# Kernel tuning notes

Measured on AMD Instinct MI355X. Metric: run time of the kernel, lower is better.

Reference implementation:

```python
import jax, jax.numpy as jnp
from jax import lax
import numpy as np

D_MODEL = 1024
BATCH = 2
SEQ = 16384
DEPTH = 4

MEM_LEN = 256
MIX_WIDTH = D_MODEL
D_FF = ((8 * D_MODEL // 3 + 255) // 256) * 256
XATTN_HEADS = 4
XATTN_HEAD_DIM = D_MODEL // XATTN_HEADS
POOL_WINDOWS = (2, 4, 8, 16)
POOL_GROUPS = 4
POOL_WIDTH = MIX_WIDTH // 2
POOL_GROUP_DIM = POOL_WIDTH // POOL_GROUPS
SGU_WIDTH = MIX_WIDTH // 2
SGU_HEADS = 4
SGU_CHUNK = 128
EVEN_IN = POOL_WIDTH + 2 * SGU_WIDTH
RWKV_WIDTH = MIX_WIDTH // 2
RWKV_HEAD_DIM = 64
RWKV_HEADS = RWKV_WIDTH // RWKV_HEAD_DIM
DECAY_RANK = 64
A_RANK = 64
GATE_RANK = 128
RWKV_IN = 3 * RWKV_WIDTH + DECAY_RANK + A_RANK + GATE_RANK
RWKV_GN_EPS = 64e-5
LRU_WIDTH = MIX_WIDTH // 2
LRU_BLOCKS = 8
LRU_BLOCK_DIM = LRU_WIDTH // LRU_BLOCKS
LRU_C = 8.0
CONV_WIDTH = 4
ODD_IN = RWKV_IN + 2 * LRU_WIDTH

N_EVEN = (DEPTH + 1) // 2
N_ODD = DEPTH // 2
LN_EPS = 1e-5
DEEPNORM_ALPHA = (2 * DEPTH) ** 0.25
DEEPNORM_BETA = (8 * DEPTH) ** -0.25
MACARON_WEIGHT = 0.5


def layer_norm(x, g, b, eps=LN_EPS):
    xf = x.astype(jnp.float32)
    mu = jnp.mean(xf, -1, keepdims=True)
    var = jnp.mean(jnp.square(xf - mu), -1, keepdims=True)
    return ((xf - mu) * lax.rsqrt(var + eps)).astype(x.dtype) * g + b


def shift_right(y):
    return jnp.pad(y[:, :-1], ((0, 0), (1, 0), (0, 0)))


def swiglu_ffn(x, w_in, w_out):
    gate, up = jnp.split(x @ w_in, 2, axis=-1)
    return (jax.nn.silu(gate) * up) @ w_out


def multiscale_pool(xa, pool_w, pool_scale):
    B, S, _ = xa.shape
    xg = xa.reshape(B, S, POOL_GROUPS, POOL_GROUP_DIM)
    csum = jnp.cumsum(xg.astype(jnp.float32), axis=1)
    pos = jnp.arange(1, S + 1, dtype=jnp.float32)[None, :, None]
    means = []
    for g, win in enumerate(POOL_WINDOWS):
        c = csum[:, :, g]
        lagged = jnp.pad(c[:, :-win], ((0, 0), (win, 0), (0, 0)))
        means.append((c - lagged) / jnp.minimum(pos, win))
    pooled = jnp.stack(means, axis=2).astype(xa.dtype) - xg
    y = jnp.einsum('bsgc,gcd->bsgd', pooled, pool_w).reshape(B, S, POOL_WIDTH)
    return y * pool_scale


def spatial_gating(u, v, ln_g, ln_b, w_s, b_s):
    B, S, W = v.shape
    v = layer_norm(v, ln_g, ln_b)
    vc = v.reshape(B, S // SGU_CHUNK, SGU_CHUNK, SGU_HEADS, W // SGU_HEADS)
    ws = jnp.tril(w_s)
    mixed = jnp.einsum('hts,bnshd->bnthd', ws, vc) + b_s.T[None, None, :, :, None]
    return u * mixed.reshape(B, S, W)


def even_mixer(x, w_in, w_out, pool_w, pool_scale, sgu_ln_g, sgu_ln_b, sgu_w, sgu_b):
    h = x @ w_in
    xa, u, v = jnp.split(h, [POOL_WIDTH, POOL_WIDTH + SGU_WIDTH], axis=-1)
    ya = multiscale_pool(xa, pool_w, pool_scale)
    yb = spatial_gating(jax.nn.gelu(u), jax.nn.gelu(v), sgu_ln_g, sgu_ln_b, sgu_w, sgu_b)
    return jnp.concatenate([ya, yb], axis=-1) @ w_out


def rwkv7_step(state, inp):
    r, w, k, v, a, b = inp
    sa = jnp.einsum('bhij,bhj->bhi', state, a)
    state = (state * w[:, :, None, :] + sa[..., None] * b[:, :, None, :]
             + v[..., None] * k[:, :, None, :])
    return state, jnp.einsum('bhij,bhj->bhi', state, r)


def rwkv7_time_mix(r, k, v, wd, ad, gd, w0, w_up, a0, a_up, g_up, k_k, k_a, r_k, gn_g, gn_b):
    B, S, W = r.shape
    H, N = RWKV_HEADS, RWKV_HEAD_DIM
    f32 = jnp.float32
    heads = lambda t: t.reshape(B, S, H, N)
    logw = -jax.nn.softplus(-(w0 + jnp.tanh(wd) @ w_up)) - 0.5
    decay = jnp.exp(-jnp.exp(logw.astype(f32)))
    a = jax.nn.sigmoid(a0 + ad @ a_up)
    g = jax.nn.sigmoid(gd) @ g_up
    kk = heads(k * k_k).astype(f32)
    kk = kk * lax.rsqrt(jnp.maximum(jnp.sum(kk * kk, -1, keepdims=True), 1e-24))
    k = k * (1 + (a - 1) * k_a)
    rh, kh, vh = heads(r), heads(k), heads(v)
    seq_first = lambda t: jnp.moveaxis(t.astype(f32), 1, 0)
    xs = (seq_first(rh), seq_first(heads(decay)), seq_first(kh), seq_first(vh),
          seq_first(-kk), seq_first(kk * heads(a).astype(f32)))
    state0 = jnp.zeros((B, H, N, N), f32)
    _, y = lax.scan(rwkv7_step, state0, xs)
    y = jnp.moveaxis(y, 0, 1)
    mu = jnp.mean(y, -1, keepdims=True)
    var = jnp.mean(jnp.square(y - mu), -1, keepdims=True)
    y = ((y - mu) * lax.rsqrt(var + RWKV_GN_EPS)).reshape(B, S, W).astype(r.dtype) * gn_g + gn_b
    bonus = jnp.sum(rh * kh * r_k, -1, keepdims=True) * vh
    return (y + bonus.reshape(B, S, W)) * g


def _linear_recurrence_combine(c1, c2):
    a1, b1 = c1
    a2, b2 = c2
    return a1 * a2, a2 * b1 + b2


def rglru_branch(xr, gate, conv_w, conv_b, w_a, b_a, w_x, b_x, lam):
    B, S, W = xr.shape
    f32 = jnp.float32
    xc = lax.conv_general_dilated(xr, conv_w[:, None, :], window_strides=(1,),
                                  padding=[(CONV_WIDTH - 1, 0)],
                                  dimension_numbers=('NWC', 'WIO', 'NWC'),
                                  feature_group_count=W) + conv_b
    xb = xc.reshape(B, S, LRU_BLOCKS, LRU_BLOCK_DIM)
    rec = jax.nn.sigmoid(jnp.einsum('bshi,hij->bshj', xb, w_a).reshape(B, S, W) + b_a)
    inp = jax.nn.sigmoid(jnp.einsum('bshi,hij->bshj', xb, w_x).reshape(B, S, W) + b_x)
    log_a = -LRU_C * rec.astype(f32) * jax.nn.softplus(-lam.astype(f32))
    a = jnp.exp(log_a)
    bx = jnp.sqrt(-jnp.expm1(2 * log_a)) * (inp * xc).astype(f32)
    _, h = lax.associative_scan(_linear_recurrence_combine, (a, bx), axis=1)
    return h.astype(xr.dtype) * jax.nn.gelu(gate)


def odd_mixer(x, w_in, w_out, mu, w0, w_up, a0, a_up, g_up, k_k, k_a, r_k, gn_g, gn_b,
              conv_w, conv_b, w_a, b_a, w_x, b_x, lam):
    h = x @ w_in
    hc, hd = h[..., :RWKV_IN], h[..., RWKV_IN:]
    hc = hc + mu * (shift_right(hc) - hc)
    sizes = [RWKV_WIDTH, RWKV_WIDTH, RWKV_WIDTH, DECAY_RANK, A_RANK, GATE_RANK]
    r, k, v, wd, ad, gd = jnp.split(hc, np.cumsum(sizes)[:-1].tolist(), axis=-1)
    yc = rwkv7_time_mix(r, k, v, wd, ad, gd, w0, w_up, a0, a_up, g_up, k_k, k_a, r_k, gn_g, gn_b)
    gate, xr = jnp.split(hd, 2, axis=-1)
    yd = rglru_branch(xr, gate, conv_w, conv_b, w_a, b_a, w_x, b_x, lam)
    return jnp.concatenate([yc, yd], axis=-1) @ w_out


def memory_cross_attention(x, mem, w_q, w_kv, w_o):
    B, S, _ = x.shape
    M = mem.shape[1]
    q = (x @ w_q).reshape(B, S, XATTN_HEADS, XATTN_HEAD_DIM)
    k, v = jnp.split(mem @ w_kv, 2, axis=-1)
    k = k.reshape(B, M, XATTN_HEADS, XATTN_HEAD_DIM)
    v = v.reshape(B, M, XATTN_HEADS, XATTN_HEAD_DIM)
    s = jnp.einsum('bshd,bmhd->bhsm', q, k, preferred_element_type=jnp.float32) * (XATTN_HEAD_DIM ** -0.5)
    p = jax.nn.softmax(s, axis=-1).astype(x.dtype)
    o = jnp.einsum('bhsm,bmhd->bshd', p, v).reshape(B, S, D_MODEL)
    return o @ w_o


def setup_inputs(seed: int = 0) -> dict:
    key = jax.random.key(seed)
    keys = jax.random.split(key, 64)
    ks = iter([keys[i] for i in range(64)])

    def nrm(shape, scale):
        return jax.random.normal(next(ks), shape, jnp.float32) * scale

    def unif(shape, lo, hi):
        return jax.random.uniform(next(ks), shape, jnp.float32, lo, hi)

    L, E, O = DEPTH, N_EVEN, N_ODD
    D, F = D_MODEL, D_FF
    beta = DEEPNORM_BETA
    x = nrm((BATCH, SEQ, D), 1.0)
    mem = nrm((BATCH, MEM_LEN, D), 1.0)
    ffn1_w_in = nrm((L, D, 2 * F), D ** -0.5)
    ffn1_w_out = nrm((L, F, D), F ** -0.5 * beta)
    ffn2_w_in = nrm((L, D, 2 * F), D ** -0.5)
    ffn2_w_out = nrm((L, F, D), F ** -0.5 * beta)
    ln_g = 1.0 + nrm((L, 4, D), 0.02)
    ln_b = nrm((L, 4, D), 0.02)
    xattn_w_q = nrm((L, D, D), D ** -0.5)
    xattn_w_kv = jnp.concatenate([nrm((L, D, D), D ** -0.5), nrm((L, D, D), D ** -0.5 * beta)], axis=-1)
    xattn_w_o = nrm((L, D, D), D ** -0.5 * beta)
    even_w_in = nrm((E, D, EVEN_IN), D ** -0.5)
    even_w_out = nrm((E, MIX_WIDTH, D), MIX_WIDTH ** -0.5 * beta)
    pool_w = nrm((E, POOL_GROUPS, POOL_GROUP_DIM, POOL_GROUP_DIM), POOL_GROUP_DIM ** -0.5)
    pool_scale = 1.0 + nrm((E, POOL_WIDTH), 0.1)
    sgu_ln_g = 1.0 + nrm((E, SGU_WIDTH), 0.02)
    sgu_ln_b = nrm((E, SGU_WIDTH), 0.02)
    sgu_w = nrm((E, SGU_HEADS, SGU_CHUNK, SGU_CHUNK), 0.02)
    sgu_b = 1.0 + nrm((E, SGU_HEADS, SGU_CHUNK), 0.01)
    odd_w_in = nrm((O, D, ODD_IN), D ** -0.5)
    odd_w_out = nrm((O, MIX_WIDTH, D), MIX_WIDTH ** -0.5 * beta)
    rwkv_mu = unif((O, RWKV_IN), 0.0, 1.0)
    rwkv_w0 = unif((O, RWKV_WIDTH), -6.0, -1.0)
    rwkv_w_up = nrm((O, DECAY_RANK, RWKV_WIDTH), 0.1 * DECAY_RANK ** -0.5)
    rwkv_a0 = nrm((O, RWKV_WIDTH), 0.1)
    rwkv_a_up = nrm((O, A_RANK, RWKV_WIDTH), 0.1 * A_RANK ** -0.5)
    rwkv_g_up = nrm((O, GATE_RANK, RWKV_WIDTH), GATE_RANK ** -0.5)
    rwkv_k_k = 0.85 + nrm((O, RWKV_WIDTH), 0.02)
    rwkv_k_a = 1.0 + nrm((O, RWKV_WIDTH), 0.02)
    rwkv_r_k = nrm((O, RWKV_HEADS, RWKV_HEAD_DIM), 0.1)
    rwkv_gn_g = 1.0 + nrm((O, RWKV_WIDTH), 0.02)
    rwkv_gn_b = nrm((O, RWKV_WIDTH), 0.02)
    lru_conv_w = nrm((O, CONV_WIDTH, LRU_WIDTH), CONV_WIDTH ** -0.5)
    lru_conv_b = nrm((O, LRU_WIDTH), 0.02)
    lru_w_a = nrm((O, LRU_BLOCKS, LRU_BLOCK_DIM, LRU_BLOCK_DIM), LRU_BLOCK_DIM ** -0.5)
    lru_b_a = nrm((O, LRU_WIDTH), 0.02)
    lru_w_x = nrm((O, LRU_BLOCKS, LRU_BLOCK_DIM, LRU_BLOCK_DIM), LRU_BLOCK_DIM ** -0.5)
    lru_b_x = nrm((O, LRU_WIDTH), 0.02)
    a_pow_c = unif((O, LRU_WIDTH), 0.9, 0.999)
    lru_lambda = -jnp.log(jnp.expm1(-jnp.log(a_pow_c) / LRU_C))
    return {
        "x": x, "mem": mem,
        "ffn1_w_in": ffn1_w_in, "ffn1_w_out": ffn1_w_out,
# ... rest of the reference not shown
```

## Files before the change

### kernel.hip

```cpp
#include <hip/hip_runtime.h>
#include <hip/hip_cooperative_groups.h>
#include <cstdio>
namespace cg = cooperative_groups;
namespace pg8 {
#define PG8_LAS __attribute__((address_space(3)))
typedef unsigned short bf16_t;
typedef short bf16x8 __attribute__((ext_vector_type(8)));
typedef float f32x4 __attribute__((ext_vector_type(4)));
typedef unsigned u32x4 __attribute__((ext_vector_type(4)));
typedef unsigned u32x2 __attribute__((ext_vector_type(2)));
constexpr int BM = 256, BK = 64, HALF = 128, HTB = HALF * BK * 2  , STAGE_BYTES = 8 * HTB, NXCD = 8, WGM = 8;

__host__ __device__ __forceinline__ int lds_byte(int r, int c) { const int st = (r >> 4) * 2 + (c >> 5), rr = r & 15, cc = c & 31, ob = rr * 64 + cc * 2; return st * 1024 + (ob ^ (((ob >> 9) & 1) << 5)); }
__host__ __device__ __forceinline__ void stage_rc(int b, int& R, int& C) { const int st = b / 1024, sb = b % 1024, swz = sb ^ (((sb >> 9) & 1) << 5); R = (st >> 1) * 16 + swz / 64; C = (st & 1) * 32 + (swz % 64) / 2; }
__host__ __device__ __forceinline__ int perm32(int rho) { const int n = rho >> 4, i = rho & 15; return 8 * (i >> 2) + 4 * n + (i & 3); }

struct Unit { int pm, pn; };
struct Gemm { const bf16_t* A; const bf16_t* Bt; int M, N, K; };

struct StaticOrder {
    int nM, nN, nwg, G, c;
    __host__ __device__ void init(int M, int N, int G_, int c_) { nM = M / BM; nN = N / BM; nwg = nM * nN; G = G_; c = c_; }
    __host__ __device__ bool next(int i, Unit& u) const {
        const long L = (long)i * G + c; if (L >= nwg) return false;
// ... 136 lines not shown

struct Args { const float* in[39]; float* out; unsigned char* ws; };
typedef const __attribute__((address_space(4))) Args* CArgsP;
__device__ __forceinline__ CArgsP argp() { CArgsP p = (CArgsP)__builtin_amdgcn_kernarg_segment_ptr(); asm volatile("" : "+s"(p)); return p; }

__device__ __forceinline__ float bf2f(unsigned short b) { return __uint_as_float(((unsigned)b) << 16); }
__device__ __forceinline__ float bfs2f(short b) { return __uint_as_float(((unsigned)(unsigned short)b) << 16); }
__device__ __forceinline__ unsigned short f2bf(float f) { unsigned u = __float_as_uint(f); u += 0x7FFFu + ((u >> 16) & 1u); return (unsigned short)(u >> 16); }
__device__ __forceinline__ unsigned pk2(float lo, float hi) { return pg8::cvt_pk_bf16(lo, hi); }
__device__ __forceinline__ float sigmoidf_(float x) { return __builtin_amdgcn_rcpf(1.0f + __expf(-x)); }
__device__ __forceinline__ float siluf_(float x) { return x * sigmoidf_(x); }
__device__ __forceinline__ float tanhf_(float y) { return 1.0f - 2.0f * __builtin_amdgcn_rcpf(1.0f + __expf(2.0f * y)); }
__device__ __forceinline__ float geluf_(float x) { return 0.5f * x * (1.0f + tanhf_(0.7978845608028654f * (x + 0.044715f * x * x * x))); }
__device__ __forceinline__ float softplusf_(float x) { return fmaxf(x, 0.0f) + __logf(1.0f + __expf(-fabsf(x))); }
__device__ __forceinline__ float wave_sum(float v) {
#pragma unroll
    for (int o = 1; o < 64; o <<= 1) v += __shfl_xor(v, o);
    return v;
}
__device__ __forceinline__ int otid() { int t = threadIdx.x; asm volatile("" : "+v"(t)); return t; }
#define LDS_SYNC_WAVE() asm volatile("s_waitcnt lgkmcnt(0)" ::: "memory")

typedef const f32x4 (&AccRef)[2][2][4][2];
struct EpiSwiGLU { static constexpr bool PERM = true, AFTER_DRAIN = false; bf16_t* O;
    __device__ __forceinline__ void operator()(AccRef acc, const pg8::Unit& u, int wr, int wc, int fr, int fq) const {
        const int row0 = u.pm * 256 + wr * 64 + fr, col0 = u.pn * 128 + wc * 32 + 8 * fq;
#pragma unroll
        for (int ai = 0; ai < 2; ++ai)
#pragma unroll
            for (int m = 0; m < 4; ++m) { bf16_t* rowp = O + (size_t)(row0 + ai * 128 + m * 16) * FF + col0;
                const f32x4 g0 = acc[ai][0][m][0], g1 = acc[ai][0][m][1], u0 = acc[ai][1][m][0], u1 = acc[ai][1][m][1];
                u32x4 o; o.x = pk2(siluf_(g0[0]) * u0[0], siluf_(g0[1]) * u0[1]); o.y = pk2(siluf_(g0[2]) * u0[2], siluf_(g0[3]) * u0[3]);
                o.z = pk2(siluf_(g1[0]) * u1[0], siluf_(g1[1]) * u1[1]); o.w = pk2(siluf_(g1[2]) * u1[2], siluf_(g1[3]) * u1[3]);
                *(u32x4*)rowp = o; }
    } };
struct EpiResid { static constexpr bool PERM = false, AFTER_DRAIN = false; const float* res; float* out; const float* MR; const float* g; const float* b; float scale; int first;
    __device__ __forceinline__ void operator()(AccRef acc, const pg8::Unit& u, int wr, int wc, int fr, int fq) const {
        const int row0 = u.pm * 256 + wr * 64 + fr, col0 = u.pn * 256 + wc * 32 + 4 * fq;
        f32x4 g4[2][2], b4[2][2];
#pragma unroll
        for (int bj = 0; bj < 2; ++bj)
#pragma unroll
            for (int n = 0; n < 2; ++n) { if (first) { g4[bj][n] = (f32x4){1.f, 1.f, 1.f, 1.f}; b4[bj][n] = (f32x4){0.f, 0.f, 0.f, 0.f}; } else { g4[bj][n] = *(const f32x4*)(g + col0 + bj * 128 + n * 16); b4[bj][n] = *(const f32x4*)(b + col0 + bj * 128 + n * 16); } }
#pragma unroll
        for (int ai = 0; ai < 2; ++ai)
#pragma unroll
            for (int m = 0; m < 4; ++m) { const int row = row0 + ai * 128 + m * 16; const size_t off = (size_t)row * DM + col0;
                const float mean = MR[2 * row], rstd = MR[2 * row + 1];
#pragma unroll
                for (int bj = 0; bj < 2; ++bj)
#pragma unroll
                    for (int n = 0; n < 2; ++n) { const size_t o = off + bj * 128 + n * 16; const f32x4 r = *(const f32x4*)(res + o);
                        const f32x4 x = (r - mean) * rstd * g4[bj][n] + b4[bj][n]; *(f32x4*)(out + o) = x * ALPHA + acc[ai][bj][m][n] * scale; } }
    } };
struct EpiBf16g { static constexpr bool PERM = true, AFTER_DRAIN = false; bf16_t* O; int ldc; int gelu_from; float scale;
    __device__ __forceinline__ void operator()(AccRef acc, const pg8::Unit& u, int wr, int wc, int fr, int fq) const {
        const int row0 = u.pm * 256 + wr * 64 + fr, col0 = u.pn * 256 + wc * 32 + 8 * fq; const bool dog = u.pn >= gelu_from;
#pragma unroll
        for (int ai = 0; ai < 2; ++ai)
#pragma unroll
            for (int m = 0; m < 4; ++m) { bf16_t* rowp = O + (size_t)(row0 + ai * 128 + m * 16) * ldc + col0;
#pragma unroll
                for (int bj = 0; bj < 2; ++bj) { f32x4 v0 = acc[ai][bj][m][0] * scale, v1 = acc[ai][bj][m][1] * scale;
                    if (dog) {
#pragma unroll
                        for (int e = 0; e < 4; ++e) { v0[e] = geluf_(v0[e]); v1[e] = geluf_(v1[e]); } }
                    u32x4 o; o.x = pk2(v0[0], v0[1]); o.y = pk2(v0[2], v0[3]); o.z = pk2(v1[0], v1[1]); o.w = pk2(v1[2], v1[3]);
                    *(u32x4*)(rowp + bj * 128) = o; } }
    } };
struct EpiKV { static constexpr bool PERM = false, AFTER_DRAIN = false; bf16_t* Kb; bf16_t* VT;
    __device__ __forceinline__ void operator()(AccRef acc, const pg8::Unit& u, int wr, int wc, int fr, int fq) const {
        const int row0 = u.pm * 256 + wr * 64 + fr, col0 = u.pn * 256 + wc * 32 + 4 * fq;
#pragma unroll
        for (int ai = 0; ai < 2; ++ai)
#pragma unroll
            for (int m = 0; m < 4; ++m) { const int row = row0 + ai * 128 + m * 16;
#pragma unroll
                for (int bj = 0; bj < 2; ++bj)
#pragma unroll
                    for (int n = 0; n < 2; ++n) { const int col = col0 + bj * 128 + n * 16; const f32x4 v = acc[ai][bj][m][n];
                        if (u.pn < 4) { u32x2 o; o.x = pk2(v[0], v[1]); o.y = pk2(v[2], v[3]); *(u32x2*)(Kb + (size_t)row * 1024 + col) = o; }
                        else { const int cc = col - 1024, hh = cc >> 8, d = cc & 255, b = row >> 8, mm = row & 255;
#pragma unroll
                            for (int e = 0; e < 4; ++e) VT[(size_t)((b * 4 + hh) * 256 + d + e) * 256 + mm] = f2bf(v[e]); } } }
    } };
struct EpiLru { static constexpr bool PERM = true, AFTER_DRAIN = false; const bf16_t* XC; const float* b_a; const float* b_x; const float* lam; bf16_t* LGA; bf16_t* BX;
    __device__ __forceinline__ void operator()(AccRef acc, const pg8::Unit& u, int wr, int wc, int fr, int fq) const {
        const int row0 = u.pm * 256 + wr * 64 + fr, ch0 = u.pn * 128 + wc * 32 + 8 * fq;
#pragma unroll
        for (int n = 0; n < 2; ++n) { float sp[4]; const f32x4 lm = *(const f32x4*)(lam + ch0 + 4 * n), ba = *(const f32x4*)(b_a + ch0 + 4 * n), bx_ = *(const f32x4*)(b_x + ch0 + 4 * n);
#pragma unroll
            for (int e = 0; e < 4; ++e) sp[e] = -8.0f * softplusf_(-lm[e]);
#pragma unroll
            for (int ai = 0; ai < 2; ++ai)
#pragma unroll
                for (int m = 0; m < 4; ++m) { const size_t off = (size_t)(row0 + ai * 128 + m * 16) * 512 + ch0 + 4 * n;
                    const u32x2 xr = *(const u32x2*)(XC + off); float xc[4] = {__uint_as_float(xr.x << 16), __uint_as_float(xr.x & 0xffff0000u), __uint_as_float(xr.y << 16), __uint_as_float(xr.y & 0xffff0000u)};
                    float la[4], bb[4];
#pragma unroll
                    for (int e = 0; e < 4; ++e) { const float rec = sigmoidf_(acc[ai][0][m][n][e] + ba[e]), inp = sigmoidf_(acc[ai][1][m][n][e] + bx_[e]);
                        const float lg = sp[e] * rec; la[e] = lg; bb[e] = sqrtf(fmaxf(1.0f - __expf(2.0f * lg), 0.0f)) * (inp * xc[e]); }
                    u32x2 o; o.x = pk2(la[0], la[1]); o.y = pk2(la[2], la[3]); *(u32x2*)(LGA + off) = o;
                    o.x = pk2(bb[0], bb[1]); o.y = pk2(bb[2], bb[3]); *(u32x2*)(BX + off) = o; } }
    } };
struct EpiPool { static constexpr bool PERM = true, AFTER_DRAIN = false; bf16_t* O; const float* scl;
    __device__ __forceinline__ void operator()(AccRef acc, const pg8::Unit& u, int wr, int wc, int fr, int fq) const {
        const int row0 = u.pm * 256 + wr * 64 + fr, col0 = u.pn * 256 + wc * 32 + 8 * fq;
#pragma unroll
        for (int ai = 0; ai < 2; ++ai)
#pragma unroll
            for (int m = 0; m < 4; ++m) { bf16_t* rowp = O + (size_t)(row0 + ai * 128 + m * 16) * 1024 + col0;
#pragma unroll
                for (int bj = 0; bj < 2; ++bj) { float v[8];
#pragma unroll
                    for (int e = 0; e < 8; ++e) v[e] = acc[ai][bj][m][e >> 2][e & 3] * scl[col0 + bj * 128 + e];
                    u32x4 o; o.x = pk2(v[0], v[1]); o.y = pk2(v[2], v[3]); o.z = pk2(v[4], v[5]); o.w = pk2(v[6], v[7]);
                    *(u32x4*)(rowp + bj * 128) = o; } }
    } };

template <class Epi> __device__ __forceinline__ void run_gemm(unsigned char* shm, const bf16_t* A, const bf16_t* Bt, int M, int N, int K, const Epi& E, int G = 0, int c = -1) {
    pg8::Gemm g; g.A = A; g.Bt = Bt; g.M = M; g.N = N; g.K = K;
    pg8::StaticOrder S; S.init(M, N, G > 0 ? G : (int)gridDim.x, c >= 0 ? c : (int)blockIdx.x);
    pg8::gemm_phase<Epi, pg8::StaticOrder>((PG8_LAS unsigned char*)shm, g, S, E);
}

template <int MODE> __device__ __forceinline__ int rowmap(int n) {
    if (MODE == 0) return n;
    const int up = n >= FF, i = up ? n - FF : n; return (i >> 7) * 256 + up * 128 + (i & 127);
}
template <int MODE> __device__ __forceinline__ void conv_tile(const float* src, int K, int N, bf16_t* dst, int tile, float* tb) {
// ... 110 lines not shown
            it += gridDim.x; const bool hn = cv_decode(a, l, it, nx);
            if (hn) cv_load(nx, tid, v);
            const int ntn = d.N >> 6, k0 = (d.tile / ntn) << 7, n0 = (d.tile % ntn) << 6;
#pragma unroll
            for (int i = 0; i < 8; ++i) { const int nn = i * 8 + (tid >> 6), kk = 2 * (tid & 63), n = n0 + nn; const int row = d.mode ? rowmap<1>(n) : n;
                *(unsigned*)(d.dst + (size_t)row * d.K + k0 + kk) = pk2(tb[kk * 65 + nn], tb[(kk + 1) * 65 + nn]); }
            __syncthreads();
            d = nx; have = hn;
        }
    }
    const int gtid = blockIdx.x * 512 + otid(), nth = gridDim.x * 512;
    if (!odd) {
        const float* pw = a->in[13] + (size_t)e * 4 * 128 * 128;
        for (int idx = gtid; idx < 512 * 512; idx += nth) { const int n = idx >> 9, k = idx & 511, g = n >> 7, d = n & 127, g2 = k >> 7, c = k & 127;
            W[W_AUX1 + idx] = (g == g2) ? f2bf(pw[(g * 128 + c) * 128 + d]) : (bf16_t)0; }
    } else {
        const float* wup = a->in[23] + (size_t)e * 64 * 512; const float* aup = a->in[25] + (size_t)e * 64 * 512; const float* gup = a->in[26] + (size_t)e * 128 * 512;
        for (int idx = gtid; idx < 1536 * 256; idx += nth) { const int n = idx >> 8, k = idx & 255, kind = n >> 9, j = n & 511; float v = 0.f;
            if (kind == 0) { if (k < 64) v = wup[k * 512 + j]; } else if (kind == 1) { if (k >= 64 && k < 128) v = aup[(k - 64) * 512 + j]; } else { if (k >= 128) v = gup[(k - 128) * 512 + j]; }
            W[W_AUX1 + idx] = f2bf(v); }
        const float* wa = a->in[34] + (size_t)e * 8 * 64 * 64; const float* wx = a->in[36] + (size_t)e * 8 * 64 * 64;
        for (int idx = gtid; idx < 1024 * 512; idx += nth) { const int n = idx >> 9, k = idx & 511, pn = n >> 8, bj = (n >> 7) & 1, cc = n & 127, ch = pn * 128 + cc, hb = ch >> 6, jj = ch & 63; float v = 0.f;
            if ((k >> 6) == hb) v = (bj ? wx : wa)[(hb * 64 + (k & 63)) * 64 + jj];
            W[W_AUX2 + idx] = f2bf(v); }
    }
}
__device__ __forceinline__ void prologue_cast(CArgsP a) {
    const int gtid = blockIdx.x * 512 + otid(), nth = gridDim.x * 512;
    const f32x4* x4 = (const f32x4*)a->in[0]; u32x2* xb = (u32x2*)(a->ws + WS_XB);
    for (int i0 = gtid; i0 < NTOK * DM / 4; i0 += nth * 8) { f32x4 v[8];
#pragma unroll
        for (int u = 0; u < 8; ++u) { const int i = i0 + u * nth; v[u] = (i < NTOK * DM / 4) ? x4[i] : (f32x4){0.f, 0.f, 0.f, 0.f}; }
#pragma unroll
        for (int u = 0; u < 8; ++u) { const int i = i0 + u * nth; if (i < NTOK * DM / 4) { u32x2 o; o.x = pk2(v[u][0], v[u][1]); o.y = pk2(v[u][2], v[u][3]); xb[i] = o; } } }
    { float* MR = (float*)(a->ws + WS_MR); for (int i = gtid; i < NTOK; i += nth) { MR[2 * i] = 0.f; MR[2 * i + 1] = 1.f; } }
    const f32x4* m4 = (const f32x4*)a->in[1]; u32x2* mb = (u32x2*)(a->ws + WS_MISC + 2 * MiB);
    for (int i = gtid; i < 512 * DM / 4; i += nth) { const f32x4 v = m4[i]; u32x2 o; o.x = pk2(v[0], v[1]); o.y = pk2(v[2], v[3]); mb[i] = o; }
}
#define DPP_F(v, ctrl) __builtin_bit_cast(float, __builtin_amdgcn_update_dpp(0, __builtin_bit_cast(int, (v)), (ctrl), 0xF, 0xF, false))
__device__ __forceinline__ float wsum_fast(float v) {
    v += DPP_F(v, 0xB1); v += DPP_F(v, 0x4E); v += DPP_F(v, 0x141); v += DPP_F(v, 0x140);
    const int iv = __builtin_bit_cast(int, v);
    const float s0 = __builtin_bit_cast(float, __builtin_amdgcn_readlane(iv, 0)), s1 = __builtin_bit_cast(float, __builtin_amdgcn_readlane(iv, 16));
    const float s2 = __builtin_bit_cast(float, __builtin_amdgcn_readlane(iv, 32)), s3 = __builtin_bit_cast(float, __builtin_amdgcn_readlane(iv, 48));
    return (s0 + s1) + (s2 + s3);
}
template <bool FINAL> __device__ __forceinline__ void ln_phase(float* xo, bf16_t* XB, float* MR, const float* g, const float* b, int bofs, int nblk) {
    const int lane = otid() & 63, wave = otid() >> 6;
    f32x4 g4[4], b4[4];
#pragma unroll
    for (int j = 0; j < 4; ++j) { g4[j] = ((const f32x4*)g)[lane + 64 * j]; b4[j] = ((const f32x4*)b)[lane + 64 * j]; }
    int row = ((int)blockIdx.x - bofs) * 8 + wave; const int rstep = nblk * 8;
    f32x4 nx[4];
    if (row < NTOK) {
#pragma unroll
        for (int j = 0; j < 4; ++j) nx[j] = ((const f32x4*)(xo + (size_t)row * DM) + lane)[64 * j];
    }
    for (; row < NTOK; row += rstep) {
        f32x4* xr = (f32x4*)(xo + (size_t)row * DM) + lane; f32x4 v[4]; float s = 0.f;
#pragma unroll
        for (int j = 0; j < 4; ++j) { v[j] = nx[j]; s += (v[j][0] + v[j][1]) + (v[j][2] + v[j][3]); }
        if (row + rstep < NTOK) {
#pragma unroll
            for (int j = 0; j < 4; ++j) nx[j] = ((const f32x4*)(xo + (size_t)(row + rstep) * DM) + lane)[64 * j];
        }
        const float mean = wsum_fast(s) * (1.f / DM); float s2 = 0.f;
#pragma unroll
        for (int j = 0; j < 4; ++j) { v[j] = v[j] - mean; s2 += (v[j][0] * v[j][0] + v[j][1] * v[j][1]) + (v[j][2] * v[j][2] + v[j][3] * v[j][3]); }
        const float rstd = rsqrtf(wsum_fast(s2) * (1.f / DM) + 1e-5f);
        if (!FINAL && lane == 0) { MR[2 * row] = mean; MR[2 * row + 1] = rstd; }
        u32x2* o8 = (u32x2*)(XB + (size_t)row * DM) + lane;
#pragma unroll
        for (int j = 0; j < 4; ++j) { const f32x4 y = v[j] * rstd * g4[j] + b4[j]; if (FINAL) xr[64 * j] = y; else { u32x2 o; o.x = pk2(y[0], y[1]); o.y = pk2(y[2], y[3]); o8[64 * j] = o; } }
    }
}
constexpr int AT_LD = 528;
__device__ __forceinline__ void attn_fill(LAS unsigned char* lds, const bf16_t* src, int ld_src, int tid) {
#pragma unroll 1
    for (int hb = 0; hb < 16; hb += 8) { u32x4 t[8];
#pragma unroll
        for (int i = 0; i < 8; ++i) { const int id = (hb + i) * 512 + tid, row = id >> 5, c = id & 31; t[i] = *(const u32x4*)(src + (size_t)row * ld_src + c * 8); }
#pragma unroll
        for (int i = 0; i < 8; ++i) { const int id = (hb + i) * 512 + tid, row = id >> 5, c = id & 31; *(LAS u32x4*)(lds + row * AT_LD + c * 16) = t[i]; } }
}
__device__ __forceinline__ void attn_phase(const bf16_t* Q, const bf16_t* Kb, const bf16_t* VT, bf16_t* O, unsigned char* shm) {
    const int tid = otid(), lane = tid & 63, wave = tid >> 6, fr = lane & 15, fq = lane >> 4;
    LAS unsigned char* lds = (LAS unsigned char*)shm;
    for (int item = blockIdx.x; item < 512; item += gridDim.x) {
        const int bh = item & 7, b = bh >> 2, h = bh & 3, row0 = b * SEQ + (item >> 3) * 256 + wave * 32;
        bf16x8 qf[2][8];
#pragma unroll
        for (int t = 0; t < 2; ++t)
#pragma unroll
            for (int ks = 0; ks < 8; ++ks) qf[t][ks] = *(const bf16x8*)(Q + (size_t)(row0 + t * 16 + fr) * DM + h * 256 + ks * 32 + fq * 8);
        attn_fill(lds, Kb + (size_t)(b * 256) * DM + h * 256, DM, tid);
        __syncthreads();
        f32x4 s[2][16];
        {
            bf16x8 kf[3][2]; f32x4 a0 = {0.f, 0.f, 0.f, 0.f}, a1 = {0.f, 0.f, 0.f, 0.f};
            const LAS unsigned char* kb = lds + fr * AT_LD + fq * 16;
#pragma unroll
            for (int pg = 0; pg < 2; ++pg)
#pragma unroll
                for (int ks = 0; ks < 2; ++ks) kf[pg][ks] = *(const LAS bf16x8*)(kb + pg * 128 + ks * 64);
#pragma unroll
            for (int g = 0; g < 64; ++g) { const int mt = g >> 2, qd = g & 3;
                if (g + 2 < 64) { const int ng = g + 2; const LAS unsigned char* np = kb + (ng >> 2) * 16 * AT_LD + (ng & 3) * 128;
// ... 45 lines not shown
                    *(u32x2*)(O + (size_t)(row0 + fr) * DM + h * 256 + dt * 16 + fq * 4) = o;
                    o.x = pk2(a1[0] * inv[1], a1[1] * inv[1]); o.y = pk2(a1[2] * inv[1], a1[3] * inv[1]);
                    *(u32x2*)(O + (size_t)(row0 + 16 + fr) * DM + h * 256 + dt * 16 + fq * 4) = o;
                    a0 = (f32x4){0.f, 0.f, 0.f, 0.f}; a1 = (f32x4){0.f, 0.f, 0.f, 0.f}; }
                __builtin_amdgcn_sched_barrier(0); }
        }
        __syncthreads();
    }
}
__device__ __forceinline__ void even_core(CArgsP a, int e, unsigned char* shm) {
    const bf16_t* H = (const bf16_t*)(a->ws + WS_H); bf16_t* POOLED = (bf16_t*)(a->ws + WS_LO); bf16_t* CONCAT = (bf16_t*)(a->ws + WS_XB);
    const int tid = otid(), lane = tid & 63, wave = tid >> 6;
    LAS float* Wl = (LAS float*)shm; LAS float* Vl = Wl + 128 * 129; LAS float* st = Vl + 128 * 128;
    const float* sgw = a->in[17] + (size_t)e * 4 * 128 * 128; const float* sgb = a->in[18] + (size_t)e * 4 * 128;
    const float* lng = a->in[15] + (size_t)e * 512; const float* lnb = a->in[16] + (size_t)e * 512;
    for (int chunk = blockIdx.x; chunk < NTOK / 128; chunk += gridDim.x) {
        const int tok0 = chunk * 128, tseq0 = tok0 & (SEQ - 1);
        {
            const int c = tid, grp = c >> 7; float hist[16]; hist[0] = 0.f;
#pragma unroll
            for (int u = 1; u < 16; ++u) { const int p = u - 16; hist[u] = (tseq0 + p >= 0) ? bf2f(H[(size_t)(tok0 + p) * 1536 + c]) : 0.f; }
            for (int tb = 0; tb < 128; tb += 16) {
#pragma unroll
                for (int u = 0; u < 16; ++u) { const int t = tb + u; const float x = bf2f(H[(size_t)(tok0 + t) * 1536 + c]); hist[u] = x;
                    const float s2 = x + hist[(u + 15) & 15];
                    const float s4 = s2 + hist[(u + 14) & 15] + hist[(u + 13) & 15];
                    const float s8 = s4 + (hist[(u + 12) & 15] + hist[(u + 11) & 15]) + (hist[(u + 10) & 15] + hist[(u + 9) & 15]);
                    const float s16 = s8 + ((hist[(u + 8) & 15] + hist[(u + 7) & 15]) + (hist[(u + 6) & 15] + hist[(u + 5) & 15])) + ((hist[(u + 4) & 15] + hist[(u + 3) & 15]) + (hist[(u + 2) & 15] + hist[(u + 1) & 15]));
                    const float sum = grp == 0 ? s2 : grp == 1 ? s4 : grp == 2 ? s8 : s16; const int win = 2 << grp, pos = tseq0 + t + 1;
                    const float dv = (float)(pos < win ? pos : win);
                    POOLED[(size_t)(tok0 + t) * 512 + c] = f2bf(sum / dv - x); }
            }
        }
#pragma unroll 4
        for (int i = 0; i < 16; ++i) { const int t = wave + 8 * i; const bf16x8 v8 = *(const bf16x8*)(H + (size_t)(tok0 + t) * 1536 + 1024 + lane * 8); float f[8], s = 0.f;
#pragma unroll
            for (int q = 0; q < 8; ++q) { f[q] = bfs2f(v8[q]); s += f[q]; }
            const float mean = wsum_fast(s) * (1.f / 512.f); float s2 = 0.f;
#pragma unroll
            for (int q = 0; q < 8; ++q) { const float d = f[q] - mean; s2 += d * d; }
            const float var = wsum_fast(s2) * (1.f / 512.f);
            if (lane == 0) { st[2 * t] = mean; st[2 * t + 1] = rsqrtf(var + 1e-5f); } }
        __syncthreads();
        for (int h = 0; h < 4; ++h) {
#pragma unroll
            for (int it = 0; it < 8; ++it) { const int idx = it * 512 + tid, t = idx >> 5, s0 = (idx & 31) * 4; const f32x4 w4 = *(const f32x4*)(sgw + (size_t)(h * 128 + t) * 128 + s0);
#pragma unroll
                for (int q = 0; q < 4; ++q) Wl[t * 129 + s0 + q] = (s0 + q <= t) ? w4[q] : 0.f; }
#pragma unroll
            for (int it = 0; it < 4; ++it) { const int idx = it * 512 + tid, s = idx >> 4, d0 = (idx & 15) * 8; const bf16x8 v8 = *(const bf16x8*)(H + (size_t)(tok0 + s) * 1536 + 1024 + h * 128 + d0);
                const float mean = st[2 * s], rstd = st[2 * s + 1];
#pragma unroll
                for (int q = 0; q < 8; ++q) Vl[s * 128 + d0 + q] = (bfs2f(v8[q]) - mean) * rstd * lng[h * 128 + d0 + q] + lnb[h * 128 + d0 + q]; }
            __syncthreads();
            const int d0 = (tid & 15) * 8, t0 = (tid >> 4) * 4;
            float acc[4][8];
#pragma unroll
            for (int i = 0; i < 4; ++i)
#pragma unroll
                for (int q = 0; q < 8; ++q) acc[i][q] = 0.f;
            for (int s = 0; s <= t0 + 3; ++s) { const f32x4 va = *(const LAS f32x4*)(Vl + s * 128 + d0), vb = *(const LAS f32x4*)(Vl + s * 128 + d0 + 4);
#pragma unroll
                for (int i = 0; i < 4; ++i) { const float w = Wl[(t0 + i) * 129 + s];
#pragma unroll
                    for (int q = 0; q < 4; ++q) { acc[i][q] += w * va[q]; acc[i][4 + q] += w * vb[q]; } } }
#pragma unroll
            for (int i = 0; i < 4; ++i) { const int t = t0 + i; const float bias = sgb[h * 128 + t]; const bf16x8 u8 = *(const bf16x8*)(H + (size_t)(tok0 + t) * 1536 + 512 + h * 128 + d0);
// ... 407 lines not shown
                    run_gemm(shm, P_LO, P_W + W_AUX1, NTOK, 512, 512, EP); GSYNC();
                } else {
                    for (int rep = 0; rep < REP_OPRE; ++rep) {
                        SK_O(odd_prep(a, e);) GSYNC();
                        { EpiBf16g EL; EL.O = P_LO; EL.ldc = 1536; EL.gelu_from = 1000; EL.scale = 1.0f; run_gemm(shm, P_AP, P_W + W_AUX1, NTOK, 1536, 256, EL); }
                        { EpiLru ER; ER.XC = P_XC; ER.b_a = a->in[35] + (size_t)e * 512; ER.b_x = a->in[37] + (size_t)e * 512; ER.lam = a->in[38] + (size_t)e * 512; ER.LGA = P_LGA; ER.BX = P_BX;
                          run_gemm(shm, P_XC, P_W + W_AUX2, NTOK, 1024, 512, ER); }
                        GSYNC();
                    }
                    for (int rep = 0; rep < REP_P1; ++rep) {
                        const int wave = otid() >> 6; LAS float* pl = (LAS float*)shm + (wave >> 1) * RW_PAIR;
                        for (int it0 = blockIdx.x * 4; it0 < 16 * NCH; it0 += gridDim.x * 4) { const int item = it0 + (wave >> 1);
                            if (wave & 1) rwkv_pass1_pair<1>(a, e, item / NCH, item % NCH, pl); else rwkv_pass1_pair<0>(a, e, item / NCH, item % NCH, pl); }
                        SK_O(lru_pass_a(a, blockIdx.x * 512 + otid(), gridDim.x * 512);)
                        GSYNC();
                    }
                    for (int rep = 0; rep < REP_CB; ++rep) {
                        if (blockIdx.x < 128) { SK_O(rwkv_combine(a, blockIdx.x, shm);) }
                        else { SK_O(lru_pass_c2(a, ((int)blockIdx.x - 128) * 512 + otid(), ((int)gridDim.x - 128) * 512);) }
                        GSYNC();
                    }
                    for (int rep = 0; rep < REP_P2; ++rep) {
                        const int wave = otid() >> 6; LAS float* pl = (LAS float*)shm + (wave >> 1) * RW_PAIR;
                        for (int it0 = blockIdx.x * 4; it0 < 16 * NCH; it0 += gridDim.x * 4) { const int item = it0 + (wave >> 1); rwkv_pass2_pair(a, e, item / NCH, item % NCH, wave & 1, pl); }
                        GSYNC();
                    }
                }
                A2 = P_XB; W2 = P_W + W_MIXOUT; K2 = 1024; scale2 = 1.0f;
            } else {
                for (int rep = 0; rep < REP_AT; ++rep) { SK_A(attn_phase(P_Qb, P_Kb, P_VT, P_Ob, shm);) GSYNC(); }
                A2 = P_Ob; W2 = P_W + W_O; K2 = 1024; scale2 = 1.0f;
            }
        }
        { EpiResid ER; ER.res = (ls == 0) ? a->in[0] : a->out; ER.out = a->out; ER.MR = (const float*)(ws + WS_MR); ER.first = (ls == 0);
          ER.g = a->in[6] + (size_t)(ls > 0 ? ls - 1 : 0) * DM; ER.b = a->in[7] + (size_t)(ls > 0 ? ls - 1 : 0) * DM; ER.scale = scale2; run_gemm(shm, A2, W2, NTOK, 1024, K2, ER); }
        GSYNC();
        for (int rep = 0; rep < REP_SYNC; ++rep) GSYNC();
        if (st == 1) {
            if (blockIdx.x < 16) { EpiKV EK; EK.Kb = P_Kb; EK.VT = P_VT; run_gemm(shm, P_MEMB, P_W + W_KV, 512, 2048, 1024, EK, 16, (int)blockIdx.x); }
            else ln_phase<false>(a->out, P_XB, (float*)(ws + WS_MR), a->in[6] + (size_t)ls * DM, a->in[7] + (size_t)ls * DM, 16, (int)gridDim.x - 16);
        } else if (ls < 15) { for (int rep = 0; rep < REP_LN; ++rep) { ln_phase<false>(a->out, P_XB, (float*)(ws + WS_MR), a->in[6] + (size_t)ls * DM, a->in[7] + (size_t)ls * DM, 0, (int)gridDim.x); if (rep + 1 < REP_LN) GSYNC(); }
            if (st == 3) for (int rep = 0; rep < REP_CV; ++rep) { convert_layer(a, l + 1, shm); if (rep + 1 < REP_CV) GSYNC(); } }
        else ln_phase<true>(a->out, P_XB, (float*)(ws + WS_MR), a->in[6] + (size_t)ls * DM, a->in[7] + (size_t)ls * DM, 0, (int)gridDim.x);
        GSYNC();
    }
}

#undef a
#undef ws
#undef P_W
#undef P_XB
#undef P_H
#undef P_LO
#undef P_AP
#undef P_XC
#undef P_LGA
#undef P_BX
#undef P_Kb
#undef P_VT
#undef P_MEMB
#undef P_Qb
#undef P_Ob
extern "C" void kernel_launch(void* const* d_in, const int* in_sizes, int n_in, void* d_out, int out_size, void* d_ws, size_t ws_size, hipStream_t stream) {
    static int grid = 0;
    if (grid == 0) {
        if (n_in != 39 || out_size != NTOK * DM || ws_size < WS_END) { fprintf(stderr, "kernel_launch: unexpected shapes (n_in %d out %d ws %zu need %zu)\n", n_in, out_size, ws_size, (size_t)WS_END); grid = -1; return; }
        int dev = 0, cus = 0, per_cu = 0;
        hipGetDevice(&dev); hipDeviceGetAttribute(&cus, hipDeviceAttributeMultiprocessorCount, dev);
        if (hipFuncSetAttribute((const void*)mega_fwd, hipFuncAttributeMaxDynamicSharedMemorySize, LDS_BYTES) != hipSuccess) { fprintf(stderr, "kernel_launch: hipFuncSetAttribute failed\n"); }
        if (hipOccupancyMaxActiveBlocksPerMultiprocessor(&per_cu, (const void*)mega_fwd, 512, LDS_BYTES) != hipSuccess || per_cu < 1) { fprintf(stderr, "kernel_launch: occupancy query says %d\n", per_cu); per_cu = 1; }
        (void)hipGetLastError();
        grid = cus > 0 ? cus : 256;
    }
    if (grid < 0) return;
    if (hipMemsetAsync((char*)d_ws + WS_BAR, 0, 16384, stream) != hipSuccess) { fprintf(stderr, "kernel_launch: memset failed\n"); return; }
    Args a{};
// ... 7 lines not shown
```

Measured before the change: 9.751 ms.

## Store residual stream in fp16 instead of fp32 between sublayers

The residual stream in the output buffer is now kept as fp16 rather than fp32. The GEMM residual epilogue reads and writes fp16, and the LayerNorm phases read fp16 and use 8-wide vector loads. The final LayerNorm loads the whole fp16 stream into registers, grid-syncs, then writes fp32 back in place. Smaller changes are a sched barrier in the SwiGLU epilogue, hoisted XC loads in the LRU epilogue, and a larger unroll factor. Residual traffic is halved, at the cost of fp16 rounding and range limits on the residual values, and the final phase holds many registers.

```diff
diff --git a/kernel.hip b/kernel.hip
--- a/kernel.hip
+++ b/kernel.hip
@@ -192,9 +192,10 @@
                 const f32x4 g0 = acc[ai][0][m][0], g1 = acc[ai][0][m][1], u0 = acc[ai][1][m][0], u1 = acc[ai][1][m][1];
                 u32x4 o; o.x = pk2(siluf_(g0[0]) * u0[0], siluf_(g0[1]) * u0[1]); o.y = pk2(siluf_(g0[2]) * u0[2], siluf_(g0[3]) * u0[3]);
                 o.z = pk2(siluf_(g1[0]) * u1[0], siluf_(g1[1]) * u1[1]); o.w = pk2(siluf_(g1[2]) * u1[2], siluf_(g1[3]) * u1[3]);
-                *(u32x4*)rowp = o; }
+                *(u32x4*)rowp = o; __builtin_amdgcn_sched_barrier(0); }
     } };
-struct EpiResid { static constexpr bool PERM = false, AFTER_DRAIN = false; const float* res; float* out; const float* MR; const float* g; const float* b; float scale; int first;
+typedef _Float16 h16; typedef h16 h16x4 __attribute__((ext_vector_type(4))); typedef h16 h16x8 __attribute__((ext_vector_type(8)));
+struct EpiResid { static constexpr bool PERM = false, AFTER_DRAIN = false; const h16* res; h16* out; const float* MR; const float* g; const float* b; float scale; int first;
     __device__ __forceinline__ void operator()(AccRef acc, const pg8::Unit& u, int wr, int wc, int fr, int fq) const {
         const int row0 = u.pm * 256 + wr * 64 + fr, col0 = u.pn * 256 + wc * 32 + 4 * fq;
         f32x4 g4[2][2], b4[2][2];
@@ -210,8 +211,9 @@
 #pragma unroll
                 for (int bj = 0; bj < 2; ++bj)
 #pragma unroll
-                    for (int n = 0; n < 2; ++n) { const size_t o = off + bj * 128 + n * 16; const f32x4 r = *(const f32x4*)(res + o);
-                        const f32x4 x = (r - mean) * rstd * g4[bj][n] + b4[bj][n]; *(f32x4*)(out + o) = x * ALPHA + acc[ai][bj][m][n] * scale; } }
+                    for (int n = 0; n < 2; ++n) { const size_t o = off + bj * 128 + n * 16; const f32x4 r = __builtin_convertvector(*(const h16x4*)(res + o), f32x4);
+                        const f32x4 x = (r - mean) * rstd * g4[bj][n] + b4[bj][n], z = x * ALPHA + acc[ai][bj][m][n] * scale;
+                        *(h16x4*)(out + o) = __builtin_convertvector(z, h16x4); } }
     } };
 struct EpiBf16g { static constexpr bool PERM = true, AFTER_DRAIN = false; bf16_t* O; int ldc; int gelu_from; float scale;
     __device__ __forceinline__ void operator()(AccRef acc, const pg8::Unit& u, int wr, int wc, int fr, int fq) const {
@@ -251,11 +253,16 @@
         for (int n = 0; n < 2; ++n) { float sp[4]; const f32x4 lm = *(const f32x4*)(lam + ch0 + 4 * n), ba = *(const f32x4*)(b_a + ch0 + 4 * n), bx_ = *(const f32x4*)(b_x + ch0 + 4 * n);
 #pragma unroll
             for (int e = 0; e < 4; ++e) sp[e] = -8.0f * softplusf_(-lm[e]);
+            u32x2 xrr[2][4];
 #pragma unroll
             for (int ai = 0; ai < 2; ++ai)
 #pragma unroll
+                for (int m = 0; m < 4; ++m) xrr[ai][m] = *(const u32x2*)(XC + (size_t)(row0 + ai * 128 + m * 16) * 512 + ch0 + 4 * n);
+#pragma unroll
+            for (int ai = 0; ai < 2; ++ai)
+#pragma unroll
                 for (int m = 0; m < 4; ++m) { const size_t off = (size_t)(row0 + ai * 128 + m * 16) * 512 + ch0 + 4 * n;
-                    const u32x2 xr = *(const u32x2*)(XC + off); float xc[4] = {__uint_as_float(xr.x << 16), __uint_as_float(xr.x & 0xffff0000u), __uint_as_float(xr.y << 16), __uint_as_float(xr.y & 0xffff0000u)};
+                    const u32x2 xr = xrr[ai][m]; float xc[4] = {__uint_as_float(xr.x << 16), __uint_as_float(xr.x & 0xffff0000u), __uint_as_float(xr.y << 16), __uint_as_float(xr.y & 0xffff0000u)};
                     float la[4], bb[4];
 #pragma unroll
                     for (int e = 0; e < 4; ++e) { const float rec = sigmoidf_(acc[ai][0][m][n][e] + ba[e]), inp = sigmoidf_(acc[ai][1][m][n][e] + bx_[e]);
@@ -432,7 +439,7 @@
 #pragma unroll
         for (int u = 0; u < 8; ++u) { const int i = i0 + u * nth; v[u] = (i < NTOK * DM / 4) ? x4[i] : (f32x4){0.f, 0.f, 0.f, 0.f}; }
 #pragma unroll
-        for (int u = 0; u < 8; ++u) { const int i = i0 + u * nth; if (i < NTOK * DM / 4) { u32x2 o; o.x = pk2(v[u][0], v[u][1]); o.y = pk2(v[u][2], v[u][3]); xb[i] = o; } } }
+        for (int u = 0; u < 8; ++u) { const int i = i0 + u * nth; if (i < NTOK * DM / 4) { u32x2 o; o.x = pk2(v[u][0], v[u][1]); o.y = pk2(v[u][2], v[u][3]); xb[i] = o; ((h16x4*)a->out)[i] = __builtin_convertvector(v[u], h16x4); } } }
     { float* MR = (float*)(a->ws + WS_MR); for (int i = gtid; i < NTOK; i += nth) { MR[2 * i] = 0.f; MR[2 * i + 1] = 1.f; } }
     const f32x4* m4 = (const f32x4*)a->in[1]; u32x2* mb = (u32x2*)(a->ws + WS_MISC + 2 * MiB);
     for (int i = gtid; i < 512 * DM / 4; i += nth) { const f32x4 v = m4[i]; u32x2 o; o.x = pk2(v[0], v[1]); o.y = pk2(v[2], v[3]); mb[i] = o; }
@@ -445,34 +452,80 @@
     const float s2 = __builtin_bit_cast(float, __builtin_amdgcn_readlane(iv, 32)), s3 = __builtin_bit_cast(float, __builtin_amdgcn_readlane(iv, 48));
     return (s0 + s1) + (s2 + s3);
 }
-template <bool FINAL> __device__ __forceinline__ void ln_phase(float* xo, bf16_t* XB, float* MR, const float* g, const float* b, int bofs, int nblk) {
+__device__ __forceinline__ void ln_phase(const void* zin, float* xo, bf16_t* XB, float* MR, const float* g, const float* b, int bofs, int nblk) {
     const int lane = otid() & 63, wave = otid() >> 6;
-    f32x4 g4[4], b4[4];
-#pragma unroll
-    for (int j = 0; j < 4; ++j) { g4[j] = ((const f32x4*)g)[lane + 64 * j]; b4[j] = ((const f32x4*)b)[lane + 64 * j]; }
     int row = ((int)blockIdx.x - bofs) * 8 + wave; const int rstep = nblk * 8;
-    f32x4 nx[4];
-    if (row < NTOK) {
-#pragma unroll
-        for (int j = 0; j < 4; ++j) nx[j] = ((const f32x4*)(xo + (size_t)row * DM) + lane)[64 * j];
-    }
-    for (; row < NTOK; row += rstep) {
-        f32x4* xr = (f32x4*)(xo + (size_t)row * DM) + lane; f32x4 v[4]; float s = 0.f;
-#pragma unroll
-        for (int j = 0; j < 4; ++j) { v[j] = nx[j]; s += (v[j][0] + v[j][1]) + (v[j][2] + v[j][3]); }
-        if (row + rstep < NTOK) {
-#pragma unroll
-            for (int j = 0; j < 4; ++j) nx[j] = ((const f32x4*)(xo + (size_t)(row + rstep) * DM) + lane)[64 * j];
+    {
+        f32x4 g4[2][2], b4[2][2];
+#pragma unroll
+        for (int j = 0; j < 2; ++j)
+#pragma unroll
+            for (int q = 0; q < 2; ++q) { g4[j][q] = *(const f32x4*)(g + 8 * lane + 512 * j + 4 * q); b4[j][q] = *(const f32x4*)(b + 8 * lane + 512 * j + 4 * q); }
+        h16x8 nx[2];
+        if (row < NTOK) {
+#pragma unroll
+            for (int j = 0; j < 2; ++j) nx[j] = *(const h16x8*)((const h16*)zin + (size_t)row * DM + 8 * lane + 512 * j);
         }
+        for (; row < NTOK; row += rstep) {
+            float v[2][8]; float s = 0.f;
+#pragma unroll
+            for (int j = 0; j < 2; ++j)
+#pragma unroll
+                for (int q = 0; q < 8; ++q) { v[j][q] = (float)nx[j][q]; s += v[j][q]; }
+            if (row + rstep < NTOK) {
+#pragma unroll
+                for (int j = 0; j < 2; ++j) nx[j] = *(const h16x8*)((const h16*)zin + (size_t)(row + rstep) * DM + 8 * lane + 512 * j);
+            }
+            const float mean = wsum_fast(s) * (1.f / DM); float s2 = 0.f;
+#pragma unroll
+            for (int j = 0; j < 2; ++j)
+#pragma unroll
+                for (int q = 0; q < 8; ++q) { v[j][q] -= mean; s2 += v[j][q] * v[j][q]; }
+            const float rstd = rsqrtf(wsum_fast(s2) * (1.f / DM) + 1e-5f);
+            if (lane == 0) { MR[2 * row] = mean; MR[2 * row + 1] = rstd; }
+#pragma unroll
+            for (int j = 0; j < 2; ++j) { float y[8];
+#pragma unroll
+                for (int q = 0; q < 8; ++q) y[q] = v[j][q] * rstd * g4[j][q >> 2][q & 3] + b4[j][q >> 2][q & 3];
+                u32x4 o; o.x = pk2(y[0], y[1]); o.y = pk2(y[2], y[3]); o.z = pk2(y[4], y[5]); o.w = pk2(y[6], y[7]);
+                *(u32x4*)(XB + (size_t)row * DM + 8 * lane + 512 * j) = o; }
+        }
+    }
+}
+__device__ __forceinline__ void ln_final_load(const h16* zin, h16x8 (&zr)[16][2]) {
+    const int lane = otid() & 63, wave = otid() >> 6;
+#pragma unroll
+    for (int i = 0; i < 16; ++i) { const int row = (int)blockIdx.x * 8 + wave + i * (int)gridDim.x * 8;
+#pragma unroll
+        for (int j = 0; j < 2; ++j) zr[i][j] = (row < NTOK) ? *(const h16x8*)(zin + (size_t)row * DM + 8 * lane + 512 * j) : (h16x8)(h16)0; }
+}
+__device__ __forceinline__ void ln_final_store(const h16x8 (&zr)[16][2], float* xo, const float* g, const float* b) {
+    const int lane = otid() & 63, wave = otid() >> 6;
+    f32x4 g4[2][2], b4[2][2];
+#pragma unroll
+    for (int j = 0; j < 2; ++j)
+#pragma unroll
+        for (int q = 0; q < 2; ++q) { g4[j][q] = *(const f32x4*)(g + 8 * lane + 512 * j + 4 * q); b4[j][q] = *(const f32x4*)(b + 8 * lane + 512 * j + 4 * q); }
+#pragma unroll
+    for (int i = 0; i < 16; ++i) { const int row = (int)blockIdx.x * 8 + wave + i * (int)gridDim.x * 8; float v[2][8]; float s = 0.f;
+#pragma unroll
+        for (int j = 0; j < 2; ++j)
+#pragma unroll
+            for (int q = 0; q < 8; ++q) { v[j][q] = (float)zr[i][j][q]; s += v[j][q]; }
         const float mean = wsum_fast(s) * (1.f / DM); float s2 = 0.f;
 #pragma unroll
-        for (int j = 0; j < 4; ++j) { v[j] = v[j] - mean; s2 += (v[j][0] * v[j][0] + v[j][1] * v[j][1]) + (v[j][2] * v[j][2] + v[j][3] * v[j][3]); }
+        for (int j = 0; j < 2; ++j)
+#pragma unroll
+            for (int q = 0; q < 8; ++q) { v[j][q] -= mean; s2 += v[j][q] * v[j][q]; }
         const float rstd = rsqrtf(wsum_fast(s2) * (1.f / DM) + 1e-5f);
-        if (!FINAL && lane == 0) { MR[2 * row] = mean; MR[2 * row + 1] = rstd; }
-        u32x2* o8 = (u32x2*)(XB + (size_t)row * DM) + lane;
-#pragma unroll
-        for (int j = 0; j < 4; ++j) { const f32x4 y = v[j] * rstd * g4[j] + b4[j]; if (FINAL) xr[64 * j] = y; else { u32x2 o; o.x = pk2(y[0], y[1]); o.y = pk2(y[2], y[3]); o8[64 * j] = o; } }
-    }
+        if (row < NTOK) {
+#pragma unroll
+            for (int j = 0; j < 2; ++j)
+#pragma unroll
+                for (int q = 0; q < 2; ++q) { f32x4 y;
+#pragma unroll
+                    for (int t = 0; t < 4; ++t) y[t] = v[j][4 * q + t] * rstd * g4[j][q][t] + b4[j][q][t];
+                    *(f32x4*)(xo + (size_t)row * DM + 8 * lane + 512 * j + 4 * q) = y; } } }
 }
 constexpr int AT_LD = 528;
 __device__ __forceinline__ void attn_fill(LAS unsigned char* lds, const bf16_t* src, int ld_src, int tid) {
@@ -584,7 +637,7 @@
                     POOLED[(size_t)(tok0 + t) * 512 + c] = f2bf(sum / dv - x); }
             }
         }
-#pragma unroll 4
+#pragma unroll 8
         for (int i = 0; i < 16; ++i) { const int t = wave + 8 * i; const bf16x8 v8 = *(const bf16x8*)(H + (size_t)(tok0 + t) * 1536 + 1024 + lane * 8); float f[8], s = 0.f;
 #pragma unroll
             for (int q = 0; q < 8; ++q) { f[q] = bfs2f(v8[q]); s += f[q]; }
@@ -1058,16 +1111,17 @@
                 A2 = P_Ob; W2 = P_W + W_O; K2 = 1024; scale2 = 1.0f;
             }
         }
-        { EpiResid ER; ER.res = (ls == 0) ? a->in[0] : a->out; ER.out = a->out; ER.MR = (const float*)(ws + WS_MR); ER.first = (ls == 0);
-          ER.g = a->in[6] + (size_t)(ls > 0 ? ls - 1 : 0) * DM; ER.b = a->in[7] + (size_t)(ls > 0 ? ls - 1 : 0) * DM; ER.scale = scale2; run_gemm(shm, A2, W2, NTOK, 1024, K2, ER); }
+        {
+            EpiResid ER; ER.res = (const h16*)a->out; ER.out = (h16*)a->out; ER.MR = (const float*)(ws + WS_MR); ER.first = (ls == 0);
+            ER.g = a->in[6] + (size_t)(ls > 0 ? ls - 1 : 0) * DM; ER.b = a->in[7] + (size_t)(ls > 0 ? ls - 1 : 0) * DM; ER.scale = scale2; run_gemm(shm, A2, W2, NTOK, 1024, K2, ER); }
         GSYNC();
         for (int rep = 0; rep < REP_SYNC; ++rep) GSYNC();
         if (st == 1) {
             if (blockIdx.x < 16) { EpiKV EK; EK.Kb = P_Kb; EK.VT = P_VT; run_gemm(shm, P_MEMB, P_W + W_KV, 512, 2048, 1024, EK, 16, (int)blockIdx.x); }
-            else ln_phase<false>(a->out, P_XB, (float*)(ws + WS_MR), a->in[6] + (size_t)ls * DM, a->in[7] + (size_t)ls * DM, 16, (int)gridDim.x - 16);
-        } else if (ls < 15) { for (int rep = 0; rep < REP_LN; ++rep) { ln_phase<false>(a->out, P_XB, (float*)(ws + WS_MR), a->in[6] + (size_t)ls * DM, a->in[7] + (size_t)ls * DM, 0, (int)gridDim.x); if (rep + 1 < REP_LN) GSYNC(); }
+            else ln_phase(a->out, nullptr, P_XB, (float*)(ws + WS_MR), a->in[6] + (size_t)ls * DM, a->in[7] + (size_t)ls * DM, 16, (int)gridDim.x - 16);
+        } else if (ls < 15) { for (int rep = 0; rep < REP_LN; ++rep) { ln_phase(a->out, nullptr, P_XB, (float*)(ws + WS_MR), a->in[6] + (size_t)ls * DM, a->in[7] + (size_t)ls * DM, 0, (int)gridDim.x); if (rep + 1 < REP_LN) GSYNC(); }
             if (st == 3) for (int rep = 0; rep < REP_CV; ++rep) { convert_layer(a, l + 1, shm); if (rep + 1 < REP_CV) GSYNC(); } }
-        else ln_phase<true>(a->out, P_XB, (float*)(ws + WS_MR), a->in[6] + (size_t)ls * DM, a->in[7] + (size_t)ls * DM, 0, (int)gridDim.x);
+        else { h16x8 zr[16][2]; ln_final_load((const h16*)a->out, zr); GSYNC(); ln_final_store(zr, a->out, a->in[6] + (size_t)ls * DM, a->in[7] + (size_t)ls * DM); }
         GSYNC();
     }
 }
```

New measurement: 9.304 ms. 1.05x faster.
